# Optimization experiments

Hardware: AMD Instinct MI355X
Metric: run time of the kernel (lower is better)

## Reference

```python
import math
import jax, jax.numpy as jnp
from jax import lax

D_MODEL = 1024
BATCH = 4
SEQ = 8192
DEPTH = 2
DEC_BATCH = 1
DEC_SEQ = 16384

GRID_W = 64
Q_BLOCK = 128
NORM_EPS = 1e-6
D_FF = 2816
D_HY = 512
HY_IN = 3 * D_HY
SHORT_CONV = 3
POS_BANDS = 16
POS_EMB = 1 + 2 * POS_BANDS
FILT_HID = 64
DECAY_TARGET = 1e-2
FAST_DECAY_PCT = 0.3
SLOW_DECAY_PCT = 1.5
HEAD_DIM = 64
N_Q_HEADS = 8
N_KV_HEADS = 2
GQA_GROUP = N_Q_HEADS // N_KV_HEADS
D_GQA = N_Q_HEADS * HEAD_DIM
D_GQA_KV = N_KV_HEADS * HEAD_DIM
ROPE_THETA = 10000.0
N_DIFF_HEADS = 4
D_DIFF = N_DIFF_HEADS * 2 * HEAD_DIM
DIFF_SUBLN_EPS = 1e-5
N_BUCKETS = 32
MAX_DISTANCE = 128
N_BRANCHES = 3
D_BRANCH = 512
OFF_HY = 0
OFF_GQ = OFF_HY + HY_IN
OFF_GK = OFF_GQ + D_GQA
OFF_GV = OFF_GK + D_GQA_KV
OFF_DQ = OFF_GV + D_GQA_KV
OFF_DK = OFF_DQ + D_DIFF
OFF_DV = OFF_DK + D_DIFF
OFF_GATE = OFF_DV + D_DIFF
IN_COLS = OFF_GATE + N_BRANCHES * D_MODEL


F32 = jnp.float32


def rms_norm(x, g, eps=NORM_EPS):
    xf = x.astype(F32)
    y = xf * lax.rsqrt(jnp.mean(xf * xf, axis=-1, keepdims=True) + eps)
    return (y * g.astype(F32)).astype(x.dtype)


def swiglu_ffn(x, norm_g, w_in, w_out):
    h = rms_norm(x, norm_g)
    gate, up = jnp.split(h @ w_in, 2, axis=-1)
    return (jax.nn.silu(gate) * up) @ w_out


def short_conv(u, w, b):
    up = jnp.pad(u, ((0, 0), (1, 1), (0, 0)))
    return up[:, :-2] * w[0] + up[:, 1:-1] * w[1] + up[:, 2:] * w[2] + b


def hyena_kernel(L, w1, b1, w2, b2, w3, freq):
    t = jnp.linspace(0.0, 1.0, L, dtype=F32)[:, None]
    band = jnp.linspace(1e-4, POS_BANDS - 1, POS_BANDS, dtype=F32)
    ang = (2.0 * math.pi / L) * jnp.arange(L, dtype=F32)[:, None] * band[None, :]
    feats = jnp.concatenate([t, jnp.cos(ang), -jnp.sin(ang)], axis=-1)
    fr = freq.astype(F32)
    h = jnp.sin(fr * (feats @ w1.astype(F32) + b1.astype(F32)))
    h = jnp.sin(fr * (h @ w2.astype(F32) + b2.astype(F32)))
    h = h @ w3.astype(F32)
    max_decay = math.log(DECAY_TARGET) / FAST_DECAY_PCT
    min_decay = math.log(DECAY_TARGET) / SLOW_DECAY_PCT
    deltas = jnp.linspace(min_decay, max_decay, D_HY, dtype=F32)
    decay = jnp.exp(-t * jnp.abs(deltas)[None, :])
    h_fwd = h[:, :D_HY] * decay
    h_bwd = h[:, D_HY:] * decay
    return jnp.concatenate([h_fwd, jnp.zeros((1, D_HY), F32), h_bwd[:0:-1]], axis=0)


def hyena_mixer(u, conv_w, conv_b, kernel, skip):
    L = u.shape[1]
    u = short_conv(u, conv_w, conv_b)
    x0, x1, v = jnp.split(u, 3, axis=-1)
    z = (v * x1).astype(F32)
    n = 2 * L
    zf = jnp.fft.rfft(z, n=n, axis=1)
    kf = jnp.fft.rfft(kernel, n=n, axis=0)
    y = jnp.fft.irfft(zf * kf[None], n=n, axis=1)[:, :L]
    y = y + z * skip.astype(F32)
    return x0 * y.astype(u.dtype)


def axial_rope_tables(L):
    rows = L // GRID_W
    row = jnp.repeat(jnp.arange(rows, dtype=F32), GRID_W)
    col = jnp.tile(jnp.arange(GRID_W, dtype=F32), rows)
    half = HEAD_DIM // 2
    inv = ROPE_THETA ** (-jnp.arange(0, half, 2, dtype=F32) / half)
    ang = jnp.concatenate([row[:, None] * inv, col[:, None] * inv], axis=-1)
    return jnp.cos(ang), jnp.sin(ang)


def apply_rope(x, cos, sin):
    shp = x.shape
    xr = x.astype(F32).reshape(shp[:-1] + (shp[-1] // 2, 2))
    c = cos[None, :, None, :]
    s = sin[None, :, None, :]
    a, b = xr[..., 0], xr[..., 1]
    out = jnp.stack([a * c - b * s, a * s + b * c], axis=-1).reshape(shp)
    return out.astype(x.dtype)


def t5_bucket(rel):
    nb = N_BUCKETS // 2
    max_exact = nb // 2
    ret = jnp.where(rel > 0, nb, 0)
    n = jnp.abs(rel)
    nf = jnp.maximum(n, 1).astype(F32)
    large = max_exact + (jnp.log(nf / max_exact) / math.log(MAX_DISTANCE / max_exact)
                         * (nb - max_exact)).astype(jnp.int32)
    large = jnp.minimum(large, nb - 1)
    return ret + jnp.where(n < max_exact, n, large)


def sweep_query_blocks(block_fn, qs):
    B, L = qs[0].shape[:2]
    nb = L // Q_BLOCK
    blocks = tuple(jnp.moveaxis(q.reshape((B, nb, Q_BLOCK) + q.shape[2:]), 1, 0) for q in qs)
    starts = jnp.arange(nb, dtype=jnp.int32) * Q_BLOCK
    out = lax.map(lambda a: block_fn(a[0], *a[1]), (starts, blocks))
    return jnp.moveaxis(out, 0, 1).reshape((B, L) + out.shape[3:])


def gqa_mixer(q, k, v, q_norm, k_norm, cos, sin):
    B, L = q.shape[:2]
    q = q.reshape(B, L, N_Q_HEADS, HEAD_DIM)
    k = k.reshape(B, L, N_KV_HEADS, HEAD_DIM)
    v = v.reshape(B, L, N_KV_HEADS, HEAD_DIM)
    q = apply_rope(rms_norm(q, q_norm), cos, sin) * (HEAD_DIM ** -0.5)
    k = apply_rope(rms_norm(k, k_norm), cos, sin)
    q = q.reshape(B, L, N_KV_HEADS, GQA_GROUP, HEAD_DIM)

    def block(start, qb):
        s = jnp.einsum('bqhgd,bkhd->bhgqk', qb, k).astype(F32)
        p = jax.nn.softmax(s, axis=-1).astype(v.dtype)
        return jnp.einsum('bhgqk,bkhd->bqhgd', p, v)

    o = sweep_query_blocks(block, (q,))
    return o.reshape(B, L, D_GQA)


def diff_mixer(q, k, v, lam_params, subln_g, rel_bias, lam_init):
    B, L = q.shape[:2]
    q = q.reshape(B, L, N_DIFF_HEADS, 2, HEAD_DIM) * (HEAD_DIM ** -0.5)
    k = k.reshape(B, L, N_DIFF_HEADS, 2, HEAD_DIM)
    v = v.reshape(B, L, N_DIFF_HEADS, 2 * HEAD_DIM)
    lp = lam_params.astype(F32)
    lam = jnp.exp(jnp.sum(lp[0] * lp[1])) - jnp.exp(jnp.sum(lp[2] * lp[3])) + lam_init
    kpos = jnp.arange(L, dtype=jnp.int32)
    table = rel_bias.astype(F32)

    def block(start, qb):
        qpos = start + jnp.arange(Q_BLOCK, dtype=jnp.int32)
        bucket = t5_bucket(kpos[None, :] - qpos[:, None])
        bias = jnp.moveaxis(table[bucket], -1, 0)
        s = jnp.einsum('bqhcd,bkhcd->bchqk', qb, k).astype(F32) + bias
        p = jax.nn.softmax(s, axis=-1)
        a = (p[:, 0] - lam * p[:, 1]).astype(v.dtype)
        return jnp.einsum('bhqk,bkhe->bqhe', a, v)

    o = sweep_query_blocks(block, (q,))
    o = rms_norm(o, subln_g, DIFF_SUBLN_EPS) * (1.0 - lam_init)
    return o.reshape(B, L, D_DIFF)


def encoder_trunk(x, P):
    L = x.shape[1]
    cos, sin = axial_rope_tables(L)
    for l in range(DEPTH):
        x = x + 0.5 * swiglu_ffn(x, P["ffn1_norm"][l], P["ffn1_w_in"][l], P["ffn1_w_out"][l])
        h = rms_norm(x, P["mix_norm"][l])
        p = h @ P["w_in"][l]
        kernel = hyena_kernel(L, P["hy_filt_w1"][l], P["hy_filt_b1"][l], P["hy_filt_w2"][l],
                              P["hy_filt_b2"][l], P["hy_filt_w3"][l], P["hy_filt_freq"][l])
        y_hy = hyena_mixer(p[..., OFF_HY:OFF_GQ], P["hy_conv_w"][l], P["hy_conv_b"][l],
                           kernel, P["hy_skip"][l])
        y_gqa = gqa_mixer(p[..., OFF_GQ:OFF_GK], p[..., OFF_GK:OFF_GV], p[..., OFF_GV:OFF_DQ],
                          P["gqa_q_norm"][l], P["gqa_k_norm"][l], cos, sin)
        lam_init = 0.8 - 0.6 * math.exp(-0.3 * l)
        y_diff = diff_mixer(p[..., OFF_DQ:OFF_DK], p[..., OFF_DK:OFF_DV], p[..., OFF_DV:OFF_GATE],
                            P["diff_lambda"][l], P["diff_subln"][l], P["rel_bias"], lam_init)
        gates = jax.nn.sigmoid(p[..., OFF_GATE:].astype(F32)).astype(x.dtype)
        wb = P["w_branch"][l]
        merged = (gates[..., 0:D_MODEL] * (y_hy @ wb[0])
                  + gates[..., D_MODEL:2 * D_MODEL] * (y_gqa @ wb[1])
                  + gates[..., 2 * D_MODEL:3 * D_MODEL] * (y_diff @ wb[2]))
        x = x + merged @ P["w_out"][l]
        x = x + 0.5 * swiglu_ffn(x, P["ffn2_norm"][l], P["ffn2_w_in"][l], P["ffn2_w_out"][l])
    return rms_norm(x, P["final_norm"])


def setup_inputs(seed: int = 0) -> dict:
    key = jax.random.key(seed)
    ks = jax.random.split(key, 32)

    def nrm(k, shape, scale):
        return jax.random.normal(k, shape, F32) * scale

    def gain(k, shape):
        return 1.0 + 0.02 * jax.random.normal(k, shape, F32)

    return {
        "x_prompt": nrm(ks[0], (BATCH, SEQ, D_MODEL), 1.0),
        "x_sample": nrm(ks[1], (DEC_BATCH, DEC_SEQ, D_MODEL), 1.0),
        "ffn1_norm": gain(ks[2], (DEPTH, D_MODEL)),
        "ffn1_w_in": nrm(ks[3], (DEPTH, D_MODEL, 2 * D_FF), D_MODEL ** -0.5),
        "ffn1_w_out": nrm(ks[4], (DEPTH, D_FF, D_MODEL), D_FF ** -0.5),
        "mix_norm": gain(ks[5], (DEPTH, D_MODEL)),
        "w_in": nrm(ks[6], (DEPTH, D_MODEL, IN_COLS), D_MODEL ** -0.5),
        "hy_conv_w": nrm(ks[7], (DEPTH, SHORT_CONV, HY_IN), SHORT_CONV ** -0.5),
        "hy_conv_b": nrm(ks[8], (DEPTH, HY_IN), 0.02),
        "hy_filt_w1": nrm(ks[9], (DEPTH, POS_EMB, FILT_HID), POS_EMB ** -0.5),
        "hy_filt_b1": nrm(ks[10], (DEPTH, FILT_HID), 0.02),
        "hy_filt_w2": nrm(ks[11], (DEPTH, FILT_HID, FILT_HID), FILT_HID ** -0.5),
        "hy_filt_b2": nrm(ks[12], (DEPTH, FILT_HID), 0.02),
        "hy_filt_w3": nrm(ks[13], (DEPTH, FILT_HID, 2 * D_HY), 0.05 * FILT_HID ** -0.5),
        "hy_filt_freq": gain(ks[14], (DEPTH, FILT_HID)),
        "hy_skip": nrm(ks[15], (DEPTH, D_HY), 1.0),
# ... rest of the reference not shown
```

## Files before the change

kernel.hip:

```cpp
#include <hip/hip_runtime.h>
#include <hip/hip_cooperative_groups.h>
#include <stdint.h>
#include <cstdio>
namespace cg = cooperative_groups;

typedef unsigned short u16;
typedef __attribute__((ext_vector_type(8))) short bf16x8;
typedef __attribute__((ext_vector_type(16))) float f32x16;
typedef __attribute__((ext_vector_type(4))) float f32x4;
typedef __attribute__((ext_vector_type(4))) unsigned u32x4;
typedef __attribute__((ext_vector_type(2))) unsigned u32x2;
typedef __attribute__((ext_vector_type(2))) __bf16 bf2_t;
typedef __attribute__((ext_vector_type(2))) float f2_t;
#define DI __device__ __forceinline__
#define MFMA(a, b, c) __builtin_amdgcn_mfma_f32_32x32x16_bf16((a), (b), (c), 0, 0, 0)

constexpr int DM = 1024, DFF = 2816, INC = 6912, TCH = 16384, NTOK = 49152;
constexpr int OFF_GQ = 1536, OFF_GK = 2048, OFF_GV = 2176, OFF_DQ = 2304, OFF_DK = 2816, OFF_DV = 3328, OFF_GATE = 3840;
constexpr float LOG2E = 1.4426950408889634f;

constexpr size_t SZ_F1IN = (size_t)5632 * 1024 * 2, SZ_F1OUT = (size_t)1024 * 2816 * 2, SZ_WIN = (size_t)6912 * 1024 * 2,
                 SZ_WBR = (size_t)3 * 1024 * 512 * 2, SZ_WOUT = (size_t)1024 * 1024 * 2;
constexpr size_t O_F1IN = 0, O_F1OUT = O_F1IN + SZ_F1IN, O_WIN = O_F1OUT + SZ_F1OUT, O_WBR = O_WIN + SZ_WIN, O_WOUT = O_WBR + SZ_WBR,
                 O_F2IN = O_WOUT + SZ_WOUT, O_F2OUT = O_F2IN + SZ_F1IN, O_FILT8 = O_F2OUT + SZ_F1OUT,
                 O_FILT16 = O_FILT8 + (size_t)512 * 16384 * 2, O_MISC = O_FILT16 + (size_t)512 * 32768 * 2,
                 O_P = O_MISC + 65536, O_HN = O_P + (size_t)TCH * INC * 2, O_ZT = O_HN + (size_t)TCH * 1024 * 2,
                 O_YT = O_ZT + (size_t)TCH * 512 * 2, O_DIFFO = O_YT + (size_t)TCH * 512 * 2, O_VTG = O_DIFFO + (size_t)TCH * 1024 * 2,
                 O_VTD = O_VTG + (size_t)TCH * 128 * 2, O_YHY = O_VTD + (size_t)TCH * 512 * 2, O_YGQ = O_YHY + (size_t)TCH * 512 * 2,
                 O_YDF = O_YGQ + (size_t)TCH * 512 * 2, O_END = O_YDF + (size_t)TCH * 512 * 2;
static_assert(O_END <= (size_t)536870912, "workspace overflow");
constexpr int SMEM_BYTES = 61440;

struct Params {
  const float* x_prompt; const float* x_sample;
  const float* ffn1_norm; const float* ffn1_w_in; const float* ffn1_w_out; const float* mix_norm; const float* w_in;
  const float* hy_conv_w; const float* hy_conv_b; const float* hy_w1; const float* hy_b1; const float* hy_w2; const float* hy_b2;
  const float* hy_w3; const float* hy_freq; const float* hy_skip;
  const float* gqa_q_norm; const float* gqa_k_norm; const float* diff_lambda; const float* diff_subln; const float* rel_bias;
  const float* w_branch; const float* w_out; const float* ffn2_norm; const float* ffn2_w_in; const float* ffn2_w_out; const float* final_norm;
  float* out; char* ws;
};

DI unsigned pack2(float a, float b) { f2_t v = {a, b}; bf2_t r = __builtin_convertvector(v, bf2_t); return __builtin_bit_cast(unsigned, r); }
DI u16 f2bf(float a) { return (u16)(pack2(a, 0.f) & 0xffffu); }
DI float bf2f(u16 v) { return __uint_as_float(((unsigned)v) << 16); }
DI float bflo(unsigned v) { return __uint_as_float(v << 16); }
DI float bfhi(unsigned v) { return __uint_as_float(v & 0xffff0000u); }
DI int otid() { int t = threadIdx.x; asm volatile("" : "+v"(t)); return t; }
DI int crow(int reg, int h) { return (reg & 3) + 8 * (reg >> 2) + 4 * h; }
DI float wave_sum(float v) {
  v += __shfl_xor(v, 32); v += __shfl_xor(v, 16); v += __shfl_xor(v, 8); v += __shfl_xor(v, 4); v += __shfl_xor(v, 2); v += __shfl_xor(v, 1);
  return v;
}
DI float half_sum(float v) {
  v += __shfl_xor(v, 16); v += __shfl_xor(v, 8); v += __shfl_xor(v, 4); v += __shfl_xor(v, 2); v += __shfl_xor(v, 1);
  return v;
}

DI void convT_tile(const float* __restrict__ src, int K, int N, u16* __restrict__ dst, int kt, int nt, int perm_half, char* smem) {
  float* t = (float*)smem;
  const int tid = otid();
  __syncthreads();
  {
    const int col = tid & 63, r0 = tid >> 6;
#pragma unroll
    for (int i = 0; i < 16; ++i) { int row = r0 + 4 * i; t[row * 65 + col] = src[(size_t)(kt * 64 + row) * N + nt * 64 + col]; }
  }
  __syncthreads();
  {
    const int nl = tid >> 2, kq = tid & 3;
    int n = nt * 64 + nl;
    if (perm_half > 0) { if (n < perm_half) n = (n >> 5) * 64 + (n & 31); else { int j = n - perm_half; n = (j >> 5) * 64 + 32 + (j & 31); } }
    u32x4 o0, o1;
#pragma unroll
    for (int i = 0; i < 4; ++i) {
      o0[i] = pack2(t[(kq * 16 + 2 * i) * 65 + nl], t[(kq * 16 + 2 * i + 1) * 65 + nl]);
      o1[i] = pack2(t[(kq * 16 + 8 + 2 * i) * 65 + nl], t[(kq * 16 + 8 + 2 * i + 1) * 65 + nl]);
    }
    u16* d = dst + (size_t)n * K + kt * 64 + kq * 16;
    *(u32x4*)d = o0; *(u32x4*)(d + 8) = o1;
  }
}

DI void filter_item(const Params& P, int layer, int L, int tb, u16* __restrict__ G, char* smem) {
  float* h1 = (float*)smem;
  float* h2 = h1 + 64 * 65;
  const int tid = otid(), lane = tid & 63, w = tid >> 6;
  const float* w1 = P.hy_w1 + layer * 33 * 64; const float* b1 = P.hy_b1 + layer * 64;
  const float* w2 = P.hy_w2 + layer * 64 * 64; const float* b2 = P.hy_b2 + layer * 64;
  const float* w3 = P.hy_w3 + layer * 64 * 1024; const float* fr = P.hy_freq + layer * 64;
  const int t = tb * 64 + lane;
  const float tl = (float)t / (float)(L - 1);
  __syncthreads();
  {
    float a[16];
#pragma unroll
    for (int u = 0; u < 16; ++u) a[u] = b1[w * 16 + u] + tl * w1[w * 16 + u];
    const float base = (float)(2.0 * 3.14159265358979323846 / (double)L) * (float)t;
    for (int b = 0; b < 16; ++b) {
      const float band = 1e-4f + (float)b * ((15.0f - 1e-4f) / 15.0f);
      const float ang = base * band;
      const float cs = cosf(ang), sn = -sinf(ang);
#pragma unroll
      for (int u = 0; u < 16; ++u) a[u] += cs * w1[(1 + b) * 64 + w * 16 + u] + sn * w1[(17 + b) * 64 + w * 16 + u];
    }
#pragma unroll
    for (int u = 0; u < 16; ++u) h1[lane * 65 + w * 16 + u] = sinf(fr[w * 16 + u] * a[u]);
  }
  __syncthreads();
  {
    float a[16];
#pragma unroll
    for (int u = 0; u < 16; ++u) a[u] = b2[w * 16 + u];
    for (int k = 0; k < 64; ++k) {
      const float hv = h1[lane * 65 + k];
#pragma unroll
      for (int u = 0; u < 16; ++u) a[u] += hv * w2[k * 64 + w * 16 + u];
    }
#pragma unroll
    for (int u = 0; u < 16; ++u) h2[lane * 65 + w * 16 + u] = sinf(fr[w * 16 + u] * a[u]);
  }
  __syncthreads();
  const float min_decay = -3.0701134573253946f, max_decay = -15.350567286626973f;
  for (int og = 0; og < 64; ++og) {
    const int o = w * 256 + og * 4;
    float a0 = 0.f, a1 = 0.f, a2 = 0.f, a3 = 0.f;
#pragma unroll 4
    for (int k = 0; k < 64; ++k) {
      const float hv = h2[lane * 65 + k];
      const f32x4 wv = *(const f32x4*)(w3 + k * 1024 + o);
      a0 += hv * wv[0]; a1 += hv * wv[1]; a2 += hv * wv[2]; a3 += hv * wv[3];
    }
    float av[4] = {a0, a1, a2, a3};
#pragma unroll
    for (int q = 0; q < 4; ++q) {
      const int oo = o + q; const int ch = oo & 511;
      const float delta = min_decay + (float)ch * ((max_decay - min_decay) / 511.0f);
      const float val = av[q] * expf(-tl * fabsf(delta));
      u16* Gc = G + (size_t)ch * (2 * L);
      if (oo < 512) Gc[L - t] = f2bf(val);
      else { if (t >= 1) Gc[L + t] = f2bf(val); else Gc[0] = 0; }
    }
  }
}

DI void norm_row_bf16(const float* __restrict__ x, const float* __restrict__ g, u16* __restrict__ out, int lane) {
  f32x4 v[4]; float ss = 0.f;
#pragma unroll
  for (int i = 0; i < 4; ++i) { v[i] = *(const f32x4*)(x + lane * 4 + 256 * i); ss += v[i][0] * v[i][0] + v[i][1] * v[i][1] + v[i][2] * v[i][2] + v[i][3] * v[i][3]; }
  ss = wave_sum(ss);
  const float rs = rsqrtf(ss * (1.0f / 1024.0f) + 1e-6f);
#pragma unroll
  for (int i = 0; i < 4; ++i) {
    const f32x4 gg = *(const f32x4*)(g + lane * 4 + 256 * i);
    u32x2 o; o[0] = pack2(v[i][0] * rs * gg[0], v[i][1] * rs * gg[1]); o[1] = pack2(v[i][2] * rs * gg[2], v[i][3] * rs * gg[3]);
    *(u32x2*)(out + lane * 4 + 256 * i) = o;
  }
}
DI void norm_row_f32_inplace(float* __restrict__ x, const float* __restrict__ g, int lane) {
  f32x4 v[4]; float ss = 0.f;
#pragma unroll
  for (int i = 0; i < 4; ++i) { v[i] = *(const f32x4*)(x + lane * 4 + 256 * i); ss += v[i][0] * v[i][0] + v[i][1] * v[i][1] + v[i][2] * v[i][2] + v[i][3] * v[i][3]; }
  ss = wave_sum(ss);
  const float rs = rsqrtf(ss * (1.0f / 1024.0f) + 1e-6f);
#pragma unroll
  for (int i = 0; i < 4; ++i) {
    const f32x4 gg = *(const f32x4*)(g + lane * 4 + 256 * i);
    f32x4 o; o[0] = v[i][0] * rs * gg[0]; o[1] = v[i][1] * rs * gg[1]; o[2] = v[i][2] * rs * gg[2]; o[3] = v[i][3] * rs * gg[3];
    *(f32x4*)(x + lane * 4 + 256 * i) = o;
  }
}

struct GemmArgs {
  const u16* A; int lda; const u16* Bt; int ldb; int K;
  u16* outb; int ldo; const float* xin; float* xout; float scale; const u16* gate; float* macc; int br;
};
enum { EPI_SWIGLU = 0, EPI_RESID = 1, EPI_PROJ = 2, EPI_MERGE = 3 };

template <int MODE>
DI void gemm_tile(const GemmArgs& g, int mt, int nt, char* smem) {
  const int tid = otid(), lane = tid & 63, w = tid >> 6, wm = w >> 1, wn = w & 1, r = lane & 31, h = lane >> 5;
  u16* As = (u16*)smem;
  u16* Bs = As + 2 * 256 * 40;
  const int m0 = mt * 256, n0 = nt * 128;
// ... 285 lines not shown
        pf[kt][s] = __builtin_bit_cast(bf16x8, pk);
      }
    }
#pragma unroll
    for (int kt = 0; kt < 2; ++kt)
#pragma unroll
      for (int s = 0; s < 2; ++s)
#pragma unroll
        for (int d = 0; d < NDT; ++d) {
          const u16* vp = Vb + (32 * d + r) * 68 + 32 * kt + 16 * s + 4 * h;
          const u32x2 lo = *(const u32x2*)vp, hi = *(const u32x2*)(vp + 8);
          u32x4 av; av[0] = lo[0]; av[1] = lo[1]; av[2] = hi[0]; av[3] = hi[1];
          O[d] = MFMA(__builtin_bit_cast(bf16x8, av), pf[kt][s], O[d]);
        }
    if (kb + 1 < nkb) {
      u16* Kw = Ks + (buf ^ 1) * KS_SZ; u16* Vw = Vs + (buf ^ 1) * VS_SZ;
#pragma unroll
      for (int i = 0; i < 2; ++i) *(u32x4*)(Kw + (lrow + 32 * i) * 72 + lcc * 8) = rk[i];
#pragma unroll
      for (int i = 0; i < VCH; ++i) {
        u16* d = Vw + (lrow + 32 * i) * 68 + lcc * 8;
        u32x2 lo, hi; lo[0] = rv[i][0]; lo[1] = rv[i][1]; hi[0] = rv[i][2]; hi[1] = rv[i][3];
        *(u32x2*)d = lo; *(u32x2*)(d + 4) = hi;
      }
    }
    __syncthreads();
  }
  l += __shfl_xor(l, 32);
  const float inv = 1.0f / l;
  u16* orow = Op + (size_t)qpos * ldo;
#pragma unroll
  for (int d = 0; d < NDT; ++d)
#pragma unroll
    for (int g4 = 0; g4 < 4; ++g4) {
      u32x2 o; o[0] = pack2(O[d][4 * g4] * inv, O[d][4 * g4 + 1] * inv); o[1] = pack2(O[d][4 * g4 + 2] * inv, O[d][4 * g4 + 3] * inv);
      *(u32x2*)(orow + 32 * d + 8 * g4 + 4 * h) = o;
    }
}

DI void hyena_item(int c, const u16* __restrict__ G, const u16* __restrict__ zT, u16* __restrict__ yT, int nseq, int L, char* smem) {
  u16* zs = (u16*)smem;
  u16* fw = zs + 20480;
  const int tid = otid(), lane = tid & 63, w = tid >> 6, r = lane & 31, h = lane >> 5;
  const int ZL = L + 2048;
  __syncthreads();
  for (int q = 0; q < nseq; ++q) {
    const u16* src = zT + ((size_t)q * 512 + c) * L;
    u16* dst = zs + q * ZL;
    const u32x4 zero = {0u, 0u, 0u, 0u};
    for (int i = tid; i < 128; i += 256) { *(u32x4*)(dst + i * 8) = zero; *(u32x4*)(dst + 1024 + L + i * 8) = zero; }
    for (int i = tid; i < (L >> 3); i += 256) *(u32x4*)(dst + 1024 + i * 8) = *(const u32x4*)(src + i * 8);
  }
  int tq[4], tJ[4];
#pragma unroll
  for (int i = 0; i < 4; ++i) { if (nseq == 2) { tq[i] = i & 1; tJ[i] = 2 * w + (i >> 1); } else { tq[i] = 0; tJ[i] = 4 * w + i; } }
  f32x16 acc[4];
#pragma unroll
  for (int i = 0; i < 4; ++i)
#pragma unroll
    for (int q = 0; q < 16; ++q) acc[i][q] = 0.f;
  const int E0 = -L + 16, ELAST = L - 32;
  const int npass = (2 * L - 32 + 8191) / 8192;
  const u16* Gc = G + (size_t)c * (2 * L);
  for (int ps = 0; ps < npass; ++ps) {
    const int ea = E0 + 8192 * ps, eb = ea + 8192;
    const int wb = L - eb - 16;
    __syncthreads();
    for (int i = tid; i < 1032; i += 256) {
      const int gi = wb + i * 8;
      u32x4 v = {0u, 0u, 0u, 0u};
      if (gi >= 0 && gi < 2 * L) v = *(const u32x4*)(Gc + gi);
      *(u32x4*)(fw + i * 8) = v;
    }
    __syncthreads();
    const int eend = (eb - 16 < ELAST) ? (eb - 16) : ELAST;
    for (int e = ea; e <= eend; e += 16) {
      bool in[4]; bool any = false;
#pragma unroll
      for (int i = 0; i < 4; ++i) { in[i] = (e >= 1024 * tJ[i] - L + 16) && (e <= 1024 * tJ[i] + 992); any = any || in[i]; }
      if (!any) continue;
      const int idx0 = L - e - r + 8 * h - wb;
      bf16x8 a;
#pragma unroll
      for (int j = 0; j < 8; ++j) a[j] = (short)fw[idx0 + j];
#pragma unroll
      for (int i = 0; i < 4; ++i) {
        if (in[i]) {
          const bf16x8 b = *(const bf16x8*)(zs + tq[i] * ZL + 1024 + 1024 * tJ[i] + 32 * r - e + 8 * h);
          acc[i] = MFMA(a, b, acc[i]);
        }
      }
    }
  }
#pragma unroll
  for (int i = 0; i < 4; ++i) {
    u16* dst = yT + ((size_t)tq[i] * 512 + c) * L + 1024 * tJ[i] + 32 * r + 4 * h;
#pragma unroll
    for (int g4 = 0; g4 < 4; ++g4) {
      u32x2 o; o[0] = pack2(acc[i][4 * g4], acc[i][4 * g4 + 1]); o[1] = pack2(acc[i][4 * g4 + 2], acc[i][4 * g4 + 3]);
      *(u32x2*)(dst + 8 * g4) = o;
    }
  }
}

DI void diff_post_item(const Params& P, int layer, float lam, float lam_init, const u16* __restrict__ dO, u16* __restrict__ ydf, int it) {
  const int tid = otid(), lane = tid & 63, w = tid >> 6;
  const int u = it * 8 + w * 2 + (lane >> 5);
  const int i = lane & 31;
  const u32x2 a = *(const u32x2*)(dO + (size_t)u * 256 + 4 * i);
  const u32x2 b = *(const u32x2*)(dO + (size_t)u * 256 + 128 + 4 * i);
  float o[4];
  o[0] = bflo(a[0]) - lam * bflo(b[0]); o[1] = bfhi(a[0]) - lam * bfhi(b[0]);
  o[2] = bflo(a[1]) - lam * bflo(b[1]); o[3] = bfhi(a[1]) - lam * bfhi(b[1]);
  const float ss = half_sum(o[0] * o[0] + o[1] * o[1] + o[2] * o[2] + o[3] * o[3]);
  const float rs = rsqrtf(ss * (1.0f / 128.0f) + 1e-5f) * (1.0f - lam_init);
  const float* g = P.diff_subln + layer * 128 + 4 * i;
  u32x2 ov; ov[0] = pack2(o[0] * rs * g[0], o[1] * rs * g[1]); ov[1] = pack2(o[2] * rs * g[2], o[3] * rs * g[3]);
  *(u32x2*)(ydf + (size_t)u * 128 + 4 * i) = ov;
}
DI void hyena_post_item(const Params& P, int layer, const u16* __restrict__ p, int L, const u16* __restrict__ yT, const u16* __restrict__ zT,
                        int ct, int tt, u16* __restrict__ yhy, char* smem) {
  float* tile = (float*)smem;
  const int tid = otid();
  const int t0 = tt * 64; const int seq = t0 / L, tl0 = t0 - seq * L;
  __syncthreads();
  {
    const int tcol = tid & 63, c0 = tid >> 6;
#pragma unroll
    for (int i = 0; i < 16; ++i) {
      const int cc = c0 + 4 * i; const int c = ct * 64 + cc;
      const size_t gi = ((size_t)seq * 512 + c) * L + tl0 + tcol;
      tile[cc * 65 + tcol] = bf2f(yT[gi]) + bf2f(zT[gi]) * P.hy_skip[layer * 512 + c];
    }
  }
  __syncthreads();
  {
    const int col = tid & 63, r0 = tid >> 6; const int c = ct * 64 + col;
    const float* cw = P.hy_conv_w + layer * 3 * 1536; const float* cb = P.hy_conv_b + layer * 1536;
    const float w0 = cw[c], w1 = cw[1536 + c], w2 = cw[3072 + c], b0 = cb[c];
#pragma unroll
    for (int i = 0; i < 16; ++i) {
      const int row = r0 + 4 * i; const int tl = tl0 + row;
      const u16* pr = p + (size_t)(t0 + row) * INC + c;
      const float xm1 = (tl > 0) ? bf2f(pr[-INC]) : 0.f, x0 = bf2f(pr[0]), xp1 = (tl < L - 1) ? bf2f(pr[INC]) : 0.f;
      const float x0c = xm1 * w0 + x0 * w1 + xp1 * w2 + b0;
      yhy[(size_t)(t0 + row) * 512 + c] = f2bf(x0c * tile[col * 65 + row]);
    }
  }
}

__global__ void __launch_bounds__(256, 2) fwd_megakernel(Params P) {
  cg::grid_group grid = cg::this_grid();
  __shared__ __attribute__((aligned(16))) char smem[SMEM_BYTES];
  const int tid = threadIdx.x, lane = tid & 63, w = tid >> 6;
  const int nb = gridDim.x, bid = blockIdx.x;
  char* ws = P.ws;
  u16* Wf1in = (u16*)(ws + O_F1IN); u16* Wf1out = (u16*)(ws + O_F1OUT); u16* Win = (u16*)(ws + O_WIN); u16* Wbr = (u16*)(ws + O_WBR);
  u16* Wout = (u16*)(ws + O_WOUT); u16* Wf2in = (u16*)(ws + O_F2IN); u16* Wf2out = (u16*)(ws + O_F2OUT);
  u16* filt8 = (u16*)(ws + O_FILT8); u16* filt16 = (u16*)(ws + O_FILT16);
  float* misc = (float*)(ws + O_MISC);
  u16* pbuf = (u16*)(ws + O_P); u16* hid = pbuf; u16* hn = (u16*)(ws + O_HN); u16* merged = hn;
  u16* zT = (u16*)(ws + O_ZT); u16* yT = (u16*)(ws + O_YT); u16* dO = (u16*)(ws + O_DIFFO); float* macc = (float*)(ws + O_ZT);
  u16* vtg = (u16*)(ws + O_VTG); u16* vtd = (u16*)(ws + O_VTD);
  u16* yhy = (u16*)(ws + O_YHY); u16* ygq = (u16*)(ws + O_YGQ); u16* ydf = (u16*)(ws + O_YDF);

  for (int layer = 0; layer < 2; ++layer) {
    {
      const int n1 = 16 * 88, n2 = 44 * 16, n3 = 16 * 108, n4 = 3 * 8 * 16, n5 = 16 * 16;
      const int nconv = n1 + n2 + n3 + n4 + n5 + n1 + n2;
      const int nfilt = 128 + 256;
      const int total = nconv + nfilt + 1;
      for (int it = bid; it < total; it += nb) {
        int t = it;
        if (t < nfilt) {
          const bool big = t < 256;
          filter_item(P, layer, big ? 16384 : 8192, big ? t : t - 256, big ? filt16 : filt8, smem);
          continue;
        }
        t -= nfilt;
        if (t < n1) { convT_tile(P.ffn1_w_in + (size_t)layer * 1024 * 5632, 1024, 5632, Wf1in, t / 88, t % 88, 2816, smem); continue; } t -= n1;
        if (t < n2) { convT_tile(P.ffn1_w_out + (size_t)layer * 2816 * 1024, 2816, 1024, Wf1out, t / 16, t % 16, 0, smem); continue; } t -= n2;
        if (t < n3) { convT_tile(P.w_in + (size_t)layer * 1024 * 6912, 1024, 6912, Win, t / 108, t % 108, 0, smem); continue; } t -= n3;
        if (t < n4) { const int br = t / 128, tt = t % 128;
          convT_tile(P.w_branch + ((size_t)layer * 3 + br) * 512 * 1024, 512, 1024, Wbr + (size_t)br * 1024 * 512, tt / 16, tt % 16, 0, smem); continue; } t -= n4;
        if (t < n5) { convT_tile(P.w_out + (size_t)layer * 1024 * 1024, 1024, 1024, Wout, t / 16, t % 16, 0, smem); continue; } t -= n5;
        if (t < n1) { convT_tile(P.ffn2_w_in + (size_t)layer * 1024 * 5632, 1024, 5632, Wf2in, t / 88, t % 88, 2816, smem); continue; } t -= n1;
        if (t < n2) { convT_tile(P.ffn2_w_out + (size_t)layer * 2816 * 1024, 2816, 1024, Wf2out, t / 16, t % 16, 0, smem); continue; } t -= n2;
        if (tid < 2) {
          const float* lp = P.diff_lambda + tid * 256;
          float s1 = 0.f, s2 = 0.f;
          for (int i = 0; i < 64; ++i) { s1 += lp[i] * lp[64 + i]; s2 += lp[128 + i] * lp[192 + i]; }
          const float lam_init = 0.8f - 0.6f * expf(-0.3f * (float)tid);
          misc[tid] = expf(s1) - expf(s2) + lam_init;
        }
        for (int i = tid; i < 4 * 257; i += 256) {
          const int hh = i / 257, idx = i % 257; const int rel = idx - 128; const int n = rel < 0 ? -rel : rel;
          int b;
          if (n < 8) b = n; else { int lg = 8 + (int)(logf((float)n / 8.0f) / 2.772588722239781f * 8.0f); b = lg < 15 ? lg : 15; }
          if (rel > 0) b += 16;
          misc[64 + i] = P.rel_bias[b * 4 + hh] * LOG2E;
        }
      }
    }
    grid.sync();
    const float lam = misc[layer];
    const float lam_init = 0.8f - 0.6f * expf(-0.3f * (float)layer);

    for (int ch = 0; ch < 3; ++ch) {
      const int nseq = (ch < 2) ? 2 : 1, L = (ch < 2) ? 8192 : 16384;
      const float* xin0 = (ch < 2) ? (P.x_prompt + (size_t)ch * TCH * DM) : P.x_sample;
      float* xres = P.out + (size_t)ch * TCH * DM;
      const float* xcur = (layer == 0) ? xin0 : xres;
      const u16* filt = (ch < 2) ? filt8 : filt16;

      for (int it = bid; it < TCH / 4; it += nb) { const int row = it * 4 + w; norm_row_bf16(xcur + (size_t)row * DM, P.ffn1_norm + layer * DM, hn + (size_t)row * DM, lane); }
      grid.sync();
      { GemmArgs g{}; g.A = hn; g.lda = DM; g.Bt = Wf1in; g.ldb = DM; g.K = DM; g.outb = hid; g.ldo = DFF;
        for (int it = bid; it < 64 * 44; it += nb) gemm_tile<EPI_SWIGLU>(g, it / 44, it % 44, smem); }
      grid.sync();
      { GemmArgs g{}; g.A = hid; g.lda = DFF; g.Bt = Wf1out; g.ldb = DFF; g.K = DFF; g.xin = xcur; g.xout = xres; g.scale = 0.5f;
        for (int it = bid; it < 64 * 8; it += nb) gemm_tile<EPI_RESID>(g, it / 8, it % 8, smem); }
      grid.sync();
      for (int it = bid; it < TCH / 4; it += nb) { const int row = it * 4 + w; norm_row_bf16(xres + (size_t)row * DM, P.mix_norm + layer * DM, hn + (size_t)row * DM, lane); }
      grid.sync();
      { GemmArgs g{}; g.A = hn; g.lda = DM; g.Bt = Win; g.ldb = DM; g.K = DM; g.outb = pbuf; g.ldo = INC;
        for (int it = bid; it < 64 * 54; it += nb) gemm_tile<EPI_PROJ>(g, it / 54, it % 54, smem); }
      grid.sync();
      {
        const int nqk = TCH * 10 / 8, ntr = 256 * 18;
        for (int it = bid; it < nqk + ntr; it += nb) {
          if (it < nqk) { qk_prep_item(P, layer, pbuf, L, it); continue; }
          const int t = it - nqk; const int tt = t / 18, cc = t % 18;
          if (cc < 2) transpose_item(P, layer, pbuf, L, 0, cc, tt, vtg, smem);
          else if (cc < 10) transpose_item(P, layer, pbuf, L, 1, cc - 2, tt, vtd, smem);
          else transpose_item(P, layer, pbuf, L, 2, cc - 10, tt, zT, smem);
        }
      }
      grid.sync();
      {
        const int nqt = L / 128;
        const int ndiff = nseq * 8 * nqt, ngqa = nseq * 8 * nqt, nhy = 512;
        for (int it = bid; it < ndiff + ngqa + nhy; it += nb) {
          if (it < ndiff) {
            const int qt = it % nqt; const int hc = (it / nqt) & 7; const int seq = it / (nqt * 8);
            const int hh = hc >> 1, cc = hc & 1;
            const size_t tb = (size_t)seq * L;
            attn_tile<128, true>(pbuf + tb * INC + OFF_DQ + hc * 64, pbuf + tb * INC + OFF_DK + hc * 64,
                                 vtd + ((size_t)seq * 512 + hh * 128) * L, L,
                                 dO + tb * 1024 + (hh * 2 + cc) * 128, 1024, qt * 128, misc + 64 + hh * 257, smem);
          } else if (it < ndiff + ngqa) {
            const int t = it - ndiff;
            const int qt = t % nqt; const int hd = (t / nqt) & 7; const int seq = t / (nqt * 8);
            const int kvh = hd >> 2;
            const size_t tb = (size_t)seq * L;
            attn_tile<64, false>(pbuf + tb * INC + OFF_GQ + hd * 64, pbuf + tb * INC + OFF_GK + kvh * 64,
                                 vtg + ((size_t)seq * 128 + kvh * 64) * L, L,
                                 ygq + tb * 512 + hd * 64, 512, qt * 128, nullptr, smem);
          } else {
            hyena_item(it - ndiff - ngqa, filt, zT, yT, nseq, L, smem);
          }
        }
      }
      grid.sync();
      {
        const int ndp = TCH * 4 / 8, nhp = 256 * 8;
        for (int it = bid; it < ndp + nhp; it += nb) {
          if (it < ndp) diff_post_item(P, layer, lam, lam_init, dO, ydf, it);
          else { const int t = it - ndp; hyena_post_item(P, layer, pbuf, L, yT, zT, t % 8, t / 8, yhy, smem); }
        }
      }
      grid.sync();
      {
        for (int it = bid; it < 64 * 8; it += nb) {
          for (int br = 0; br < 3; ++br) {
            GemmArgs g{}; g.A = (br == 0) ? yhy : (br == 1 ? ygq : ydf); g.lda = 512; g.Bt = Wbr + (size_t)br * 1024 * 512; g.ldb = 512; g.K = 512;
            g.gate = pbuf; g.macc = macc; g.outb = merged; g.br = br;
            gemm_tile<EPI_MERGE>(g, it / 8, it % 8, smem);
          }
        }
      }
      grid.sync();
      { GemmArgs g{}; g.A = merged; g.lda = DM; g.Bt = Wout; g.ldb = DM; g.K = DM; g.xin = xres; g.xout = xres; g.scale = 1.0f;
        for (int it = bid; it < 64 * 8; it += nb) gemm_tile<EPI_RESID>(g, it / 8, it % 8, smem); }
      grid.sync();
      for (int it = bid; it < TCH / 4; it += nb) { const int row = it * 4 + w; norm_row_bf16(xres + (size_t)row * DM, P.ffn2_norm + layer * DM, hn + (size_t)row * DM, lane); }
      grid.sync();
      { GemmArgs g{}; g.A = hn; g.lda = DM; g.Bt = Wf2in; g.ldb = DM; g.K = DM; g.outb = hid; g.ldo = DFF;
        for (int it = bid; it < 64 * 44; it += nb) gemm_tile<EPI_SWIGLU>(g, it / 44, it % 44, smem); }
      grid.sync();
      { GemmArgs g{}; g.A = hid; g.lda = DFF; g.Bt = Wf2out; g.ldb = DFF; g.K = DFF; g.xin = xres; g.xout = xres; g.scale = 0.5f;
        for (int it = bid; it < 64 * 8; it += nb) gemm_tile<EPI_RESID>(g, it / 8, it % 8, smem); }
      grid.sync();
    }
  }
  for (int it = bid; it < NTOK / 4; it += nb) { const int row = it * 4 + w; norm_row_f32_inplace(P.out + (size_t)row * DM, P.final_norm, lane); }
}

extern "C" void kernel_launch(void* const* d_in, const int* in_sizes, int n_in, void* d_out, int out_size, void* d_ws, size_t ws_size,
                              hipStream_t stream) {
  static int grid_blocks = 0;
  if (!grid_blocks) {
    int dev = 0, cus = 0, per_cu = 0;
    hipGetDevice(&dev);
    hipDeviceGetAttribute(&cus, hipDeviceAttributeMultiprocessorCount, dev);
    hipOccupancyMaxActiveBlocksPerMultiprocessor(&per_cu, fwd_megakernel, 256, 0);
    if (per_cu < 1) per_cu = 1;
    if (per_cu > 2) per_cu = 2;
    grid_blocks = cus * per_cu;
  }
  Params p{};
  const float* const* in = (const float* const*)d_in;
  p.x_prompt = in[0]; p.x_sample = in[1]; p.ffn1_norm = in[2]; p.ffn1_w_in = in[3]; p.ffn1_w_out = in[4]; p.mix_norm = in[5]; p.w_in = in[6];
  p.hy_conv_w = in[7]; p.hy_conv_b = in[8]; p.hy_w1 = in[9]; p.hy_b1 = in[10]; p.hy_w2 = in[11]; p.hy_b2 = in[12]; p.hy_w3 = in[13];
  p.hy_freq = in[14]; p.hy_skip = in[15]; p.gqa_q_norm = in[16]; p.gqa_k_norm = in[17]; p.diff_lambda = in[18]; p.diff_subln = in[19];
  p.rel_bias = in[20]; p.w_branch = in[21]; p.w_out = in[22]; p.ffn2_norm = in[23]; p.ffn2_w_in = in[24]; p.ffn2_w_out = in[25]; p.final_norm = in[26];
  p.out = (float*)d_out; p.ws = (char*)d_ws;
  void* args[] = {&p};
  hipError_t e = hipLaunchCooperativeKernel((void*)fwd_megakernel, dim3(grid_blocks), dim3(256), args, 0, stream);
  if (e != hipSuccess) fprintf(stderr, "cooperative launch failed: %s (grid %d)\n", hipGetErrorString(e), grid_blocks);
}
```

Before: 27.78 ms.

## Replace cooperative grid syncs with hierarchical per-XCD atomic barrier

Swaps cg grid.sync() for a custom two-level barrier: blocks first arrive on a per-XCD counter, then one leader per XCD arrives on a top-level counter and releases its local group through a generation word. This is meant to cut cross-die atomic traffic and latency on the many grid-wide barriers per layer. The diff also adds REP_* macros, all set to 1, that can replay phases for profiling, plus a memset of the barrier words before each launch. It risks ordering bugs from the relaxed atomics and fences, and it relies on a spin timeout cap.

```diff
diff --git a/kernel.hip b/kernel.hip
--- a/kernel.hip
+++ b/kernel.hip
@@ -30,6 +30,76 @@
                  O_YDF = O_YGQ + (size_t)TCH * 512 * 2, O_END = O_YDF + (size_t)TCH * 512 * 2;
 static_assert(O_END <= (size_t)536870912, "workspace overflow");
 constexpr int SMEM_BYTES = 61440;
+#define REP_GEMM 1
+#define REP_ATTN 1
+#define REP_HY 1
+#define REP_SMALL 1
+#define REP_SYNC 1
+#define GSYNC() do { for (int rs_ = 0; rs_ < REP_SYNC; ++rs_) xcd_barrier(xb); } while (0)
+
+
+#define XB_TMO      128
+#define XB_XCNT(j)  (256  + 64 * (j))
+#define XB_XSUB(j)  (1280 + 64 * (j))
+#define XB_XGEN(j)  (2304 + 64 * (j))
+#define XB_TOP      3328
+#define XB_TOPGEN   3392
+#define XCD_BAR_WORDS 3456
+#define XB_SPIN_CAP (1u << 21)
+#define LAS __attribute__((address_space(3)))
+DI unsigned xb_ld(unsigned* p)              { return __hip_atomic_load(p, __ATOMIC_RELAXED, __HIP_MEMORY_SCOPE_AGENT); }
+DI unsigned xb_add(unsigned* p, unsigned v) { return __hip_atomic_fetch_add(p, v, __ATOMIC_RELAXED, __HIP_MEMORY_SCOPE_AGENT); }
+DI unsigned xb_xcc_id() { return (unsigned)__builtin_amdgcn_s_getreg((3 << 11) | 20) & 0xFu; }
+#define XB_SPIN(cond, bar) do { unsigned _sp = 0; while (cond) { __builtin_amdgcn_s_sleep(1); \
+    if ((++_sp & 255u) == 0u) { if (xb_ld(&(bar)[XB_TMO])) break; if (_sp > XB_SPIN_CAP) { atomicAdd(&(bar)[XB_TMO], 1u); break; } } } } while (0)
+struct XcdBarrier { unsigned* bar; unsigned x; volatile LAS unsigned* st; };
+DI XcdBarrier xcd_barrier_post(unsigned* bar, volatile LAS unsigned* st) {
+  XcdBarrier b; b.bar = bar; b.x = xb_xcc_id(); b.st = st;
+  if (threadIdx.x == 0) (void)xb_add(&bar[XB_XCNT(b.x)], 1u);
+  return b;
+}
+DI void xcd_barrier_complete(unsigned* bar, unsigned x, unsigned& nloc, unsigned& nx) {
+  const unsigned G = gridDim.x * gridDim.y * gridDim.z;
+  unsigned sum, cnt, mine, sp = 0u;
+  for (;;) {
+    sum = 0u; cnt = 0u; mine = 0u;
+#pragma unroll
+    for (unsigned j = 0; j < 16; ++j) { const unsigned c = xb_ld(&bar[XB_XCNT(j)]); sum += c; cnt += (c > 0u) ? 1u : 0u; mine = (j == x) ? c : mine; }
+    if (sum == G) break;
+    __builtin_amdgcn_s_sleep(1);
+    if ((++sp & 255u) == 0u) { if (xb_ld(&bar[XB_TMO])) break; if (sp > XB_SPIN_CAP) { atomicAdd(&bar[XB_TMO], 1u); break; } }
+  }
+  nloc = mine > 0u ? mine : 1u; nx = cnt > 0u ? cnt : 1u;
+}
+DI void xcd_barrier(const XcdBarrier& b) {
+  asm volatile("s_waitcnt vmcnt(0)" ::: "memory");
+  __syncthreads();
+  if (threadIdx.x == 0) {
+    unsigned* bar = b.bar;
+    __builtin_amdgcn_s_waitcnt(0);
+    unsigned nloc = b.st[0], nx = b.st[1];
+    if (nloc == 0u) { xcd_barrier_complete(bar, b.x, nloc, nx); b.st[0] = nloc; b.st[1] = nx; }
+    const unsigned old = xb_add(&bar[XB_XSUB(b.x)], 1u);
+    const unsigned gen = old / nloc;
+    if (old + 1u == (gen + 1u) * nloc) {
+      __builtin_amdgcn_fence(__ATOMIC_RELEASE, "agent");
+      asm volatile("s_waitcnt vmcnt(0)" ::: "memory");
+      const unsigned og = xb_add(&bar[XB_TOP], 1u);
+      const unsigned tg = og / nx;
+      if (og + 1u == (tg + 1u) * nx) xb_add(&bar[XB_TOPGEN], 1u);
+      else XB_SPIN(xb_ld(&bar[XB_TOPGEN]) == tg, bar);
+      __builtin_amdgcn_fence(__ATOMIC_ACQUIRE, "agent");
+      xb_add(&bar[XB_XGEN(b.x)], 1u);
+      asm volatile("s_waitcnt vmcnt(0)" ::: "memory");
+    } else {
+      XB_SPIN(xb_ld(&bar[XB_XGEN(b.x)]) == gen, bar);
+      __builtin_amdgcn_fence(__ATOMIC_ACQUIRE, "agent");
+      asm volatile("s_waitcnt vmcnt(0)" ::: "memory");
+    }
+  }
+  __syncthreads();
+}
+constexpr size_t O_BAR = O_MISC + 16384;
 
 struct Params {
   const float* x_prompt; const float* x_sample;
@@ -621,9 +691,13 @@
 __global__ void __launch_bounds__(256, 2) fwd_megakernel(Params P) {
   cg::grid_group grid = cg::this_grid();
   __shared__ __attribute__((aligned(16))) char smem[SMEM_BYTES];
+  __shared__ uint4 xb_words;
   const int tid = threadIdx.x, lane = tid & 63, w = tid >> 6;
   const int nb = gridDim.x, bid = blockIdx.x;
   char* ws = P.ws;
+  if (tid == 0) xb_words = make_uint4(0u, 0u, 0u, 0u);
+  __syncthreads();
+  XcdBarrier xb = xcd_barrier_post((unsigned*)(ws + O_BAR), (volatile LAS unsigned*)&xb_words);
   u16* Wf1in = (u16*)(ws + O_F1IN); u16* Wf1out = (u16*)(ws + O_F1OUT); u16* Win = (u16*)(ws + O_WIN); u16* Wbr = (u16*)(ws + O_WBR);
   u16* Wout = (u16*)(ws + O_WOUT); u16* Wf2in = (u16*)(ws + O_F2IN); u16* Wf2out = (u16*)(ws + O_F2OUT);
   u16* filt8 = (u16*)(ws + O_FILT8); u16* filt16 = (u16*)(ws + O_FILT16);
@@ -671,7 +745,7 @@
         }
       }
     }
-    grid.sync();
+    if (layer == 0) grid.sync(); else GSYNC();
     const float lam = misc[layer];
     const float lam_init = 0.8f - 0.6f * expf(-0.3f * (float)layer);
 
@@ -682,19 +756,19 @@
       const float* xcur = (layer == 0) ? xin0 : xres;
       const u16* filt = (ch < 2) ? filt8 : filt16;
 
-      for (int it = bid; it < TCH / 4; it += nb) { const int row = it * 4 + w; norm_row_bf16(xcur + (size_t)row * DM, P.ffn1_norm + layer * DM, hn + (size_t)row * DM, lane); }
-      grid.sync();
+      for (int rp = 0; rp < REP_SMALL; ++rp) for (int it = bid; it < TCH / 4; it += nb) { const int row = it * 4 + w; norm_row_bf16(xcur + (size_t)row * DM, P.ffn1_norm + layer * DM, hn + (size_t)row * DM, lane); }
+      GSYNC();
       { GemmArgs g{}; g.A = hn; g.lda = DM; g.Bt = Wf1in; g.ldb = DM; g.K = DM; g.outb = hid; g.ldo = DFF;
-        for (int it = bid; it < 64 * 44; it += nb) gemm_tile<EPI_SWIGLU>(g, it / 44, it % 44, smem); }
-      grid.sync();
+        for (int rp = 0; rp < REP_GEMM; ++rp) for (int it = bid; it < 64 * 44; it += nb) gemm_tile<EPI_SWIGLU>(g, it / 44, it % 44, smem); }
+      GSYNC();
       { GemmArgs g{}; g.A = hid; g.lda = DFF; g.Bt = Wf1out; g.ldb = DFF; g.K = DFF; g.xin = xcur; g.xout = xres; g.scale = 0.5f;
-        for (int it = bid; it < 64 * 8; it += nb) gemm_tile<EPI_RESID>(g, it / 8, it % 8, smem); }
-      grid.sync();
-      for (int it = bid; it < TCH / 4; it += nb) { const int row = it * 4 + w; norm_row_bf16(xres + (size_t)row * DM, P.mix_norm + layer * DM, hn + (size_t)row * DM, lane); }
-      grid.sync();
+        for (int rp = 0; rp < REP_GEMM; ++rp) { if (rp > 0) { g.xin = xres; g.scale = 0.f; } for (int it = bid; it < 64 * 8; it += nb) gemm_tile<EPI_RESID>(g, it / 8, it % 8, smem); } }
+      GSYNC();
+      for (int rp = 0; rp < REP_SMALL; ++rp) for (int it = bid; it < TCH / 4; it += nb) { const int row = it * 4 + w; norm_row_bf16(xres + (size_t)row * DM, P.mix_norm + layer * DM, hn + (size_t)row * DM, lane); }
+      GSYNC();
       { GemmArgs g{}; g.A = hn; g.lda = DM; g.Bt = Win; g.ldb = DM; g.K = DM; g.outb = pbuf; g.ldo = INC;
-        for (int it = bid; it < 64 * 54; it += nb) gemm_tile<EPI_PROJ>(g, it / 54, it % 54, smem); }
-      grid.sync();
+        for (int rp = 0; rp < REP_GEMM; ++rp) for (int it = bid; it < 64 * 54; it += nb) gemm_tile<EPI_PROJ>(g, it / 54, it % 54, smem); }
+      GSYNC();
       {
         const int nqk = TCH * 10 / 8, ntr = 256 * 18;
         for (int it = bid; it < nqk + ntr; it += nb) {
@@ -705,11 +779,13 @@
           else transpose_item(P, layer, pbuf, L, 2, cc - 10, tt, zT, smem);
         }
       }
-      grid.sync();
+      GSYNC();
       {
         const int nqt = L / 128;
         const int ndiff = nseq * 8 * nqt, ngqa = nseq * 8 * nqt, nhy = 512;
-        for (int it = bid; it < ndiff + ngqa + nhy; it += nb) {
+        const int nrep = (REP_ATTN > REP_HY) ? REP_ATTN : REP_HY;
+        for (int rp = 0; rp < nrep; ++rp) for (int it = bid; it < ndiff + ngqa + nhy; it += nb) {
+          if (it < ndiff + ngqa ? (rp >= REP_ATTN) : (rp >= REP_HY)) continue;
           if (it < ndiff) {
             const int qt = it % nqt; const int hc = (it / nqt) & 7; const int seq = it / (nqt * 8);
             const int hh = hc >> 1, cc = hc & 1;
@@ -730,17 +806,17 @@
           }
         }
       }
-      grid.sync();
+      GSYNC();
       {
         const int ndp = TCH * 4 / 8, nhp = 256 * 8;
-        for (int it = bid; it < ndp + nhp; it += nb) {
+        for (int rp = 0; rp < REP_SMALL; ++rp) for (int it = bid; it < ndp + nhp; it += nb) {
           if (it < ndp) diff_post_item(P, layer, lam, lam_init, dO, ydf, it);
           else { const int t = it - ndp; hyena_post_item(P, layer, pbuf, L, yT, zT, t % 8, t / 8, yhy, smem); }
         }
       }
-      grid.sync();
+      GSYNC();
       {
-        for (int it = bid; it < 64 * 8; it += nb) {
+        for (int rp = 0; rp < REP_GEMM; ++rp) for (int it = bid; it < 64 * 8; it += nb) {
           for (int br = 0; br < 3; ++br) {
             GemmArgs g{}; g.A = (br == 0) ? yhy : (br == 1 ? ygq : ydf); g.lda = 512; g.Bt = Wbr + (size_t)br * 1024 * 512; g.ldb = 512; g.K = 512;
             g.gate = pbuf; g.macc = macc; g.outb = merged; g.br = br;
@@ -748,18 +824,18 @@
           }
         }
       }
-      grid.sync();
+      GSYNC();
       { GemmArgs g{}; g.A = merged; g.lda = DM; g.Bt = Wout; g.ldb = DM; g.K = DM; g.xin = xres; g.xout = xres; g.scale = 1.0f;
-        for (int it = bid; it < 64 * 8; it += nb) gemm_tile<EPI_RESID>(g, it / 8, it % 8, smem); }
-      grid.sync();
-      for (int it = bid; it < TCH / 4; it += nb) { const int row = it * 4 + w; norm_row_bf16(xres + (size_t)row * DM, P.ffn2_norm + layer * DM, hn + (size_t)row * DM, lane); }
-      grid.sync();
+        for (int rp = 0; rp < REP_GEMM; ++rp) { if (rp > 0) { g.xin = xres; g.scale = 0.f; } for (int it = bid; it < 64 * 8; it += nb) gemm_tile<EPI_RESID>(g, it / 8, it % 8, smem); } }
+      GSYNC();
+      for (int rp = 0; rp < REP_SMALL; ++rp) for (int it = bid; it < TCH / 4; it += nb) { const int row = it * 4 + w; norm_row_bf16(xres + (size_t)row * DM, P.ffn2_norm + layer * DM, hn + (size_t)row * DM, lane); }
+      GSYNC();
       { GemmArgs g{}; g.A = hn; g.lda = DM; g.Bt = Wf2in; g.ldb = DM; g.K = DM; g.outb = hid; g.ldo = DFF;
-        for (int it = bid; it < 64 * 44; it += nb) gemm_tile<EPI_SWIGLU>(g, it / 44, it % 44, smem); }
-      grid.sync();
+        for (int rp = 0; rp < REP_GEMM; ++rp) for (int it = bid; it < 64 * 44; it += nb) gemm_tile<EPI_SWIGLU>(g, it / 44, it % 44, smem); }
+      GSYNC();
       { GemmArgs g{}; g.A = hid; g.lda = DFF; g.Bt = Wf2out; g.ldb = DFF; g.K = DFF; g.xin = xres; g.xout = xres; g.scale = 0.5f;
-        for (int it = bid; it < 64 * 8; it += nb) gemm_tile<EPI_RESID>(g, it / 8, it % 8, smem); }
-      grid.sync();
+        for (int rp = 0; rp < REP_GEMM; ++rp) { if (rp > 0) { g.xin = xres; g.scale = 0.f; } for (int it = bid; it < 64 * 8; it += nb) gemm_tile<EPI_RESID>(g, it / 8, it % 8, smem); } }
+      GSYNC();
     }
   }
   for (int it = bid; it < NTOK / 4; it += nb) { const int row = it * 4 + w; norm_row_f32_inplace(P.out + (size_t)row * DM, P.final_norm, lane); }
@@ -770,9 +846,9 @@
   static int grid_blocks = 0;
   if (!grid_blocks) {
     int dev = 0, cus = 0, per_cu = 0;
-    hipGetDevice(&dev);
-    hipDeviceGetAttribute(&cus, hipDeviceAttributeMultiprocessorCount, dev);
-    hipOccupancyMaxActiveBlocksPerMultiprocessor(&per_cu, fwd_megakernel, 256, 0);
+    (void)hipGetDevice(&dev);
+    (void)hipDeviceGetAttribute(&cus, hipDeviceAttributeMultiprocessorCount, dev);
+    (void)hipOccupancyMaxActiveBlocksPerMultiprocessor(&per_cu, fwd_megakernel, 256, 0);
     if (per_cu < 1) per_cu = 1;
     if (per_cu > 2) per_cu = 2;
     grid_blocks = cus * per_cu;
@@ -785,6 +861,7 @@
   p.rel_bias = in[20]; p.w_branch = in[21]; p.w_out = in[22]; p.ffn2_norm = in[23]; p.ffn2_w_in = in[24]; p.ffn2_w_out = in[25]; p.final_norm = in[26];
   p.out = (float*)d_out; p.ws = (char*)d_ws;
   void* args[] = {&p};
+  (void)hipMemsetAsync((char*)d_ws + O_BAR, 0, XCD_BAR_WORDS * 4, stream);
   hipError_t e = hipLaunchCooperativeKernel((void*)fwd_megakernel, dim3(grid_blocks), dim3(256), args, 0, stream);
   if (e != hipSuccess) fprintf(stderr, "cooperative launch failed: %s (grid %d)\n", hipGetErrorString(e), grid_blocks);
 }
```

Measured after the change: 24.76 ms. 1.12x faster.
